# Kernel tuning notes

Measured on AMD Instinct MI355X. Metric: run time of the kernel, lower is better.

The kernel has to match this reference:

```python
import math
import jax, jax.numpy as jnp
from jax import lax

D_MODEL = 1024
BATCH = 8
SEQ = 4096
DEPTH = 2

CHUNK = 64
SSD_HEADS = 16
SSD_HEAD_DIM = 64
SSD_INNER = SSD_HEADS * SSD_HEAD_DIM
SSD_GROUPS = 2
SSD_STATE = 128
SSD_CONV = 4
SSD_CHUNK = CHUNK
SSD_CONV_DIM = SSD_INNER + 2 * SSD_GROUPS * SSD_STATE
SGU_BLOCK = 128
SGU_GROUPS = 8
SGU_WIDTH = 1024
SGU_GROUP_DIM = SGU_WIDTH // SGU_GROUPS
EVEN_IN = SSD_INNER + SSD_CONV_DIM + SSD_HEADS + 2 * SGU_WIDTH
EVEN_MIX = SSD_INNER + SGU_WIDTH
DIFF_HEADS = 8
DIFF_HEAD_DIM = 64
DIFF_V_DIM = 2 * DIFF_HEAD_DIM
DIFF_QK = DIFF_HEADS * 2 * DIFF_HEAD_DIM
Q_BLOCK = 128
D_FF = 4 * D_MODEL
DEEPNORM_ALPHA = (2 * DEPTH) ** 0.25
DEEPNORM_BETA = (8 * DEPTH) ** -0.25
N_EVEN = (DEPTH + 1) // 2
N_ODD = DEPTH // 2
LN_EPS = 1e-5


def layer_norm(x, g, b):
    xf = x.astype(jnp.float32)
    mu = jnp.mean(xf, axis=-1, keepdims=True)
    var = jnp.mean(jnp.square(xf - mu), axis=-1, keepdims=True)
    y = (xf - mu) * lax.rsqrt(var + LN_EPS) * g.astype(jnp.float32) + b.astype(jnp.float32)
    return y.astype(x.dtype)


def rms_norm(x, w):
    xf = x.astype(jnp.float32)
    y = xf * lax.rsqrt(jnp.mean(jnp.square(xf), axis=-1, keepdims=True) + LN_EPS)
    return (y * w.astype(jnp.float32)).astype(x.dtype)


def causal_dwconv(x, w, b):
    c = x.shape[-1]
    y = lax.conv_general_dilated(x, w[:, None, :].astype(x.dtype), window_strides=(1,),
                                 padding=[(SSD_CONV - 1, 0)],
                                 dimension_numbers=('NWC', 'WIO', 'NWC'),
                                 feature_group_count=c)
    return y + b.astype(x.dtype)


def ssd_chunked_scan(x, dt, a, bm, cm):
    bsz, s, h, p = x.shape
    L = SSD_CHUNK
    nc = s // L
    g = SSD_GROUPS
    hg = h // g
    n = bm.shape[-1]
    xdt = (x * dt[..., None]).reshape(bsz, nc, L, g, hg, p)
    da = (dt * a).reshape(bsz, nc, L, g, hg)
    bm = bm.reshape(bsz, nc, L, g, n)
    cm = cm.reshape(bsz, nc, L, g, n)
    a_cs = jnp.cumsum(da, axis=2)
    causal = jnp.tril(jnp.ones((L, L), dtype=bool))
    seg = a_cs[:, :, :, None] - a_cs[:, :, None, :]
    decay = jnp.exp(jnp.where(causal[None, None, :, :, None, None], seg, -jnp.inf))
    cb = jnp.einsum('bctgn,bcsgn->bctsg', cm, bm)
    y_diag = jnp.einsum('bctsgh,bcsghp->bctghp', cb[..., None] * decay, xdt)
    state_decay = jnp.exp(a_cs[:, :, -1:] - a_cs)
    chunk_states = jnp.einsum('bclgn,bclgh,bclghp->bcghpn', bm, state_decay, xdt)
    chunk_decay = jnp.exp(a_cs[:, :, -1])

    def step(state, inp):
        s_c, d_c = inp
        return d_c[..., None, None] * state + s_c, state

    h0 = jnp.zeros((bsz, g, hg, p, n), jnp.float32)
    _, prev = lax.scan(step, h0, (jnp.moveaxis(chunk_states, 1, 0), jnp.moveaxis(chunk_decay, 1, 0)))
    prev = jnp.moveaxis(prev, 0, 1)
    y_off = jnp.einsum('bctgn,bcghpn,bctgh->bctghp', cm, prev, jnp.exp(a_cs))
    return (y_diag + y_off).reshape(bsz, s, h, p)


def ssd_mixer(z, xbc, dt_raw, conv_w, conv_b, dt_bias, a_log, d_skip, norm_w):
    bsz, s, _ = z.shape
    f32 = jnp.float32
    xbc = jax.nn.silu(causal_dwconv(xbc, conv_w, conv_b))
    xs, bm, cm = jnp.split(xbc, [SSD_INNER, SSD_INNER + SSD_GROUPS * SSD_STATE], axis=-1)
    xs = xs.astype(f32).reshape(bsz, s, SSD_HEADS, SSD_HEAD_DIM)
    bm = bm.astype(f32).reshape(bsz, s, SSD_GROUPS, SSD_STATE)
    cm = cm.astype(f32).reshape(bsz, s, SSD_GROUPS, SSD_STATE)
    dt = jax.nn.softplus(dt_raw.astype(f32) + dt_bias.astype(f32))
    a = -jnp.exp(a_log.astype(f32))
    y = ssd_chunked_scan(xs, dt, a, bm, cm) + xs * d_skip.astype(f32)[:, None]
    y = y.reshape(bsz, s, SSD_INNER) * jax.nn.silu(z.astype(f32))
    yg = y.reshape(bsz, s, SSD_GROUPS, SSD_INNER // SSD_GROUPS)
    yg = yg * lax.rsqrt(jnp.mean(jnp.square(yg), axis=-1, keepdims=True) + LN_EPS)
    y = yg.reshape(bsz, s, SSD_INNER) * norm_w.astype(f32)
    return y.astype(z.dtype)


def sgu_mixer(proj, ln_g, ln_b, w_s, b_s):
    bsz, s, _ = proj.shape
    u, v = jnp.split(jax.nn.gelu(proj, approximate=False), 2, axis=-1)
    v = layer_norm(v, ln_g, ln_b)
    nb = s // SGU_BLOCK
    v = v.reshape(bsz, nb, SGU_BLOCK, SGU_GROUPS, SGU_GROUP_DIM)
    cpos = jnp.arange(SGU_BLOCK) // CHUNK
    mask = cpos[:, None] >= cpos[None, :]
    w = jnp.where(mask[None], w_s, jnp.zeros_like(w_s))
    mixed = jnp.einsum('gts,bnsgc->bntgc', w, v) + b_s.T[None, None, :, :, None]
    return u * mixed.reshape(bsz, s, SGU_WIDTH)


def alibi_slopes(n_heads):
    return jnp.exp2(-8.0 * jnp.arange(1, n_heads + 1, dtype=jnp.float32) / n_heads)


def diff_attention(x, w_qkv, lq1, lk1, lq2, lk2, subln_w, w_out, lambda_init):
    bsz, s, _ = x.shape
    f32 = jnp.float32
    qkv = x @ w_qkv
    q, k, v = jnp.split(qkv, [DIFF_QK, 2 * DIFF_QK], axis=-1)
    q = q.reshape(bsz, s, DIFF_HEADS, 2, DIFF_HEAD_DIM)
    k = k.reshape(bsz, s, DIFF_HEADS, 2, DIFF_HEAD_DIM)
    v = v.reshape(bsz, s, DIFF_HEADS, DIFF_V_DIM)
    lam = (jnp.exp(jnp.sum(lq1.astype(f32) * lk1.astype(f32)))
           - jnp.exp(jnp.sum(lq2.astype(f32) * lk2.astype(f32))) + lambda_init)
    slopes = alibi_slopes(DIFF_HEADS)
    nb = s // Q_BLOCK
    qb = jnp.moveaxis(q.reshape(bsz, nb, Q_BLOCK, DIFF_HEADS, 2, DIFF_HEAD_DIM), 1, 0)
    k_pos = jnp.arange(s)
    scale = DIFF_HEAD_DIM ** -0.5

    def block(args):
        q_i, i = args
        q_pos = i * Q_BLOCK + jnp.arange(Q_BLOCK)
        sc = jnp.einsum('bqhmd,bkhmd->bhmqk', q_i, k, preferred_element_type=f32) * scale
        dist = jnp.abs(q_pos[:, None] - k_pos[None, :]).astype(f32)
        allowed = (k_pos[None, :] // CHUNK) <= (q_pos[:, None] // CHUNK)
        bias = jnp.where(allowed[None], -slopes[:, None, None] * dist[None], -jnp.inf)
        pr = jax.nn.softmax(sc + bias[None, :, None], axis=-1)
        attn = pr[:, :, 0] - lam * pr[:, :, 1]
        return jnp.einsum('bhqk,bkhe->bqhe', attn.astype(v.dtype), v)

    o = lax.map(block, (qb, jnp.arange(nb)))
    o = jnp.moveaxis(o, 0, 1).reshape(bsz, s, DIFF_HEADS, DIFF_V_DIM)
    o = rms_norm(o, subln_w) * (1.0 - lambda_init)
    return o.reshape(bsz, s, DIFF_HEADS * DIFF_V_DIM) @ w_out


def setup_inputs(seed: int = 0) -> dict:
    key = jax.random.key(seed)
    ks = jax.random.split(key, 28)
    f32 = jnp.float32

    def nrm(k, shape, sd):
        return sd * jax.random.normal(k, shape, f32)

    x = jax.random.normal(ks[0], (BATCH, SEQ, D_MODEL), f32)
    even_w_in = nrm(ks[1], (N_EVEN, D_MODEL, EVEN_IN), D_MODEL ** -0.5)
    even_conv_w = nrm(ks[2], (N_EVEN, SSD_CONV, SSD_CONV_DIM), SSD_CONV ** -0.5)
    even_conv_b = nrm(ks[3], (N_EVEN, SSD_CONV_DIM), 0.01)
    dt0 = jnp.exp(jax.random.uniform(ks[4], (N_EVEN, SSD_HEADS), f32, math.log(1e-3), math.log(1e-1)))
    even_dt_bias = dt0 + jnp.log(-jnp.expm1(-dt0))
    even_a_log = jnp.log(jax.random.uniform(ks[5], (N_EVEN, SSD_HEADS), f32, 1.0, 16.0))
    even_d = 1.0 + nrm(ks[6], (N_EVEN, SSD_HEADS), 0.1)
    even_ssd_norm_w = 1.0 + nrm(ks[7], (N_EVEN, SSD_INNER), 0.02)
    even_sgu_ln_g = 1.0 + nrm(ks[8], (N_EVEN, SGU_WIDTH), 0.02)
    even_sgu_ln_b = nrm(ks[9], (N_EVEN, SGU_WIDTH), 0.02)
    even_sgu_w = nrm(ks[10], (N_EVEN, SGU_GROUPS, SGU_BLOCK, SGU_BLOCK), 0.5 * SGU_BLOCK ** -0.5)
    even_sgu_b = 1.0 + nrm(ks[11], (N_EVEN, SGU_GROUPS, SGU_BLOCK), 0.02)
    even_w_out = nrm(ks[12], (N_EVEN, EVEN_MIX, D_MODEL), EVEN_MIX ** -0.5 * DEEPNORM_BETA)
    w_qk = nrm(ks[13], (N_ODD, D_MODEL, 2 * DIFF_QK), D_MODEL ** -0.5)
    w_v = nrm(ks[14], (N_ODD, D_MODEL, DIFF_HEADS * DIFF_V_DIM), D_MODEL ** -0.5 * DEEPNORM_BETA)
    odd_w_qkv = jnp.concatenate([w_qk, w_v], axis=-1)
    odd_lambda_q1 = nrm(ks[15], (N_ODD, DIFF_HEAD_DIM), 0.1)
    odd_lambda_k1 = nrm(ks[16], (N_ODD, DIFF_HEAD_DIM), 0.1)
    odd_lambda_q2 = nrm(ks[17], (N_ODD, DIFF_HEAD_DIM), 0.1)
    odd_lambda_k2 = nrm(ks[18], (N_ODD, DIFF_HEAD_DIM), 0.1)
    odd_subln_w = 1.0 + nrm(ks[19], (N_ODD, DIFF_V_DIM), 0.02)
    odd_w_out = nrm(ks[20], (N_ODD, DIFF_HEADS * DIFF_V_DIM, D_MODEL),
                    (DIFF_HEADS * DIFF_V_DIM) ** -0.5 * DEEPNORM_BETA)
    ln_mix_g = 1.0 + nrm(ks[21], (DEPTH, D_MODEL), 0.02)
    ln_mix_b = nrm(ks[22], (DEPTH, D_MODEL), 0.02)
    ln_ffn_g = 1.0 + nrm(ks[23], (DEPTH, D_MODEL), 0.02)
    ln_ffn_b = nrm(ks[24], (DEPTH, D_MODEL), 0.02)
    mlp_w_up = nrm(ks[25], (DEPTH, D_MODEL, D_FF), D_MODEL ** -0.5 * DEEPNORM_BETA)
    mlp_w_down = nrm(ks[26], (DEPTH, D_FF, D_MODEL), D_FF ** -0.5 * DEEPNORM_BETA)
    return {'x': x, 'even_w_in': even_w_in, 'even_conv_w': even_conv_w, 'even_conv_b': even_conv_b,
            'even_dt_bias': even_dt_bias, 'even_a_log': even_a_log, 'even_d': even_d,
            'even_ssd_norm_w': even_ssd_norm_w, 'even_sgu_ln_g': even_sgu_ln_g,
            'even_sgu_ln_b': even_sgu_ln_b, 'even_sgu_w': even_sgu_w, 'even_sgu_b': even_sgu_b,
            'even_w_out': even_w_out, 'odd_w_qkv': odd_w_qkv, 'odd_lambda_q1': odd_lambda_q1,
            'odd_lambda_k1': odd_lambda_k1, 'odd_lambda_q2': odd_lambda_q2, 'odd_lambda_k2': odd_lambda_k2,
            'odd_subln_w': odd_subln_w, 'odd_w_out': odd_w_out, 'ln_mix_g': ln_mix_g, 'ln_mix_b': ln_mix_b,
            'ln_ffn_g': ln_ffn_g, 'ln_ffn_b': ln_ffn_b, 'mlp_w_up': mlp_w_up, 'mlp_w_down': mlp_w_down}


def reference(x, even_w_in, even_conv_w, even_conv_b, even_dt_bias, even_a_log, even_d,
              even_ssd_norm_w, even_sgu_ln_g, even_sgu_ln_b, even_sgu_w, even_sgu_b, even_w_out,
              odd_w_qkv, odd_lambda_q1, odd_lambda_k1, odd_lambda_q2, odd_lambda_k2, odd_subln_w,
              odd_w_out, ln_mix_g, ln_mix_b, ln_ffn_g, ln_ffn_b, mlp_w_up, mlp_w_down):
    h = x
    split_pts = [SSD_INNER, SSD_INNER + SSD_CONV_DIM, SSD_INNER + SSD_CONV_DIM + SSD_HEADS]
    for l in range(DEPTH):
        i = l // 2
        if l % 2 == 0:
            proj = h @ even_w_in[i]
            z, xbc, dt_raw, sgu_in = jnp.split(proj, split_pts, axis=-1)
# ... rest of the reference not shown
```

## Files before the change

kernel.hip:

```cpp
#include <hip/hip_runtime.h>
#include <hip/hip_cooperative_groups.h>
#include <cstdio>
#include <cstdint>
namespace cg = cooperative_groups;
namespace pg8 {
#define PG8_LAS __attribute__((address_space(3)))
typedef unsigned short bf16_t;
typedef short bf16x8 __attribute__((ext_vector_type(8)));
typedef float f32x4 __attribute__((ext_vector_type(4)));
typedef unsigned u32x4 __attribute__((ext_vector_type(4)));
constexpr int BM = 256, BK = 64, HALF = 128, HTB = HALF * BK * 2  , STAGE_BYTES = 8 * HTB, NXCD = 8, WGM = 8;

__host__ __device__ __forceinline__ int lds_byte(int r, int c) { const int st = (r >> 4) * 2 + (c >> 5), rr = r & 15, cc = c & 31, ob = rr * 64 + cc * 2; return st * 1024 + (ob ^ (((ob >> 9) & 1) << 5)); }
__host__ __device__ __forceinline__ void stage_rc(int b, int& R, int& C) { const int st = b / 1024, sb = b % 1024, swz = sb ^ (((sb >> 9) & 1) << 5); R = (st >> 1) * 16 + swz / 64; C = (st & 1) * 32 + (swz % 64) / 2; }
__host__ __device__ __forceinline__ int perm32(int rho) { const int n = rho >> 4, i = rho & 15; return 8 * (i >> 2) + 4 * n + (i & 3); }

struct Unit { int pm, pn; };
struct Gemm { const bf16_t* A; const bf16_t* Bt; int M, N, K; };

struct StaticOrder {
    int nM, nN, nwg, G, c;
    __host__ __device__ void init(int M, int N, int G_, int c_) { nM = M / BM; nN = N / BM; nwg = nM * nN; G = G_; c = c_; }
    __host__ __device__ bool next(int i, Unit& u) const {
        const long L = (long)i * G + c; if (L >= nwg) return false;
        int wgid = (int)L; { const int q = nwg / NXCD, r = nwg % NXCD, xcd = wgid % NXCD, off = wgid / NXCD; wgid = (xcd < r ? xcd * (q + 1) : r * (q + 1) + (xcd - r) * q) + off; }
        const int nig = WGM * nN, gid = wgid / nig, fm = gid * WGM, gsz = (nM - fm) < WGM ? (nM - fm) : WGM;
        u.pm = fm + ((wgid % nig) % gsz); u.pn = (wgid % nig) / gsz; return true;
    }
    __device__ __forceinline__ void a_ready(const Unit&) const {}
    __device__ __forceinline__ void done(const Unit&) const {}
};
__device__ __forceinline__ unsigned cvt_pk_bf16(float lo, float hi) { unsigned r; asm volatile("v_cvt_pk_bf16_f32 %0, %1, %2" : "=v"(r) : "v"(lo), "v"(hi)); return r; }
typedef float f32x2 __attribute__((ext_vector_type(2)));
__device__ __forceinline__ f32x2 gelu_pk(f32x2 v) {
    const f32x2 av = __builtin_elementwise_abs(v), d = av * 0.2316418882f + 1.0f;
    f32x2 t; t.x = __builtin_amdgcn_rcpf(d.x); t.y = __builtin_amdgcn_rcpf(d.y);
    f32x2 q = t * 0.5307027145f + (-0.7265760135f); q = q * t + 0.7107068705f; q = q * t + (-0.142248368f); q = q * t + 0.127414796f; q = q * t;
    const f32x2 s = (v * v) * (-0.72134752044f);
    f32x2 e; e.x = __builtin_amdgcn_exp2f(s.x); e.y = __builtin_amdgcn_exp2f(s.y);
    const f32x2 m = v * (q * e), r = v - m;
    f32x2 o; o.x = v.x < 0.f ? m.x : r.x; o.y = v.y < 0.f ? m.y : r.y; return o;
}
typedef unsigned u32x4e __attribute__((ext_vector_type(4)));
template <int ACT  > struct EpiPlain {
    static constexpr bool PERM = true, AFTER_DRAIN = false;
    bf16_t* O; int ldc;
    __device__ __forceinline__ void operator()(const f32x4 (&acc)[2][2][4][2], const Unit& u, int wr, int wc, int fr, int fq) const {
        const int row0 = u.pm * BM + wr * 64 + fr, col0 = u.pn * BM + wc * 32 + 8 * fq;
#pragma unroll
        for (int ai = 0; ai < 2; ++ai)
#pragma unroll
            for (int m = 0; m < 4; ++m) { bf16_t* rowp = O + (size_t)(row0 + ai * HALF + m * 16) * ldc + col0;
#pragma unroll
                for (int bj = 0; bj < 2; ++bj) { f32x4 v0 = acc[ai][bj][m][0], v1 = acc[ai][bj][m][1];
                    if (ACT == 2) {
#pragma unroll
                        for (int e = 0; e < 4; ++e) { const float a = v0[e] > 0.f ? v0[e] : 0.f, b = v1[e] > 0.f ? v1[e] : 0.f; v0[e] = a * a; v1[e] = b * b; } }
                    u32x4e w; w.x = cvt_pk_bf16(v0[0], v0[1]); w.y = cvt_pk_bf16(v0[2], v0[3]); w.z = cvt_pk_bf16(v1[0], v1[1]); w.w = cvt_pk_bf16(v1[2], v1[3]);
                    *(u32x4e*)(rowp + bj * HALF) = w; } }
    }
};
struct EpiInProj {
    static constexpr bool PERM = true, AFTER_DRAIN = false;
    bf16_t *Z, *XBC, *UV; float* DT;
    __device__ __forceinline__ void operator()(const f32x4 (&acc)[2][2][4][2], const Unit& u, int wr, int wc, int fr, int fq) const {
        const int row0 = u.pm * BM + wr * 64 + fr;
        if (u.pn == 18) {
            if (wc == 0 && fq < 2) {
#pragma unroll
                for (int ai = 0; ai < 2; ++ai)
#pragma unroll
                    for (int m = 0; m < 4; ++m) { float* rp = DT + (size_t)(row0 + ai * HALF + m * 16) * 16 + 8 * fq;
                        *(f32x4*)(rp) = acc[ai][0][m][0]; *(f32x4*)(rp + 4) = acc[ai][0][m][1]; }
            }
            return;
        }
        bf16_t* base; int ldc, colt; bool act;
        if (u.pn < 4) { base = Z; ldc = 1024; colt = u.pn * BM; act = false; }
        else if (u.pn < 10) { base = XBC; ldc = 1536; colt = (u.pn - 4) * BM; act = false; }
        else { base = UV; ldc = 2048; colt = (u.pn - 10) * BM; act = true; }
        const int col0 = colt + wc * 32 + 8 * fq;
#pragma unroll
        for (int ai = 0; ai < 2; ++ai)
#pragma unroll
            for (int m = 0; m < 4; ++m) { bf16_t* rowp = base + (size_t)(row0 + ai * HALF + m * 16) * ldc + col0;
#pragma unroll
                for (int bj = 0; bj < 2; ++bj) { f32x4 v0 = acc[ai][bj][m][0], v1 = acc[ai][bj][m][1];
// ... 58 lines not shown
    bf16x8 At[4][2], B0[2][2], B1[2][2];
    const char* cA = (const char*)g.A + (size_t)cur.pm * tstep; const char* cB = (const char*)g.Bt + (size_t)cur.pn * tstep;
    S.a_ready(cur);
    if constexpr (SP2) {
        PG8_STAGE(PG8_SB(0, 0), cB, voffB); PG8_STAGE(PG8_SB(0, 1), cB + hstep, voffB); PG8_STAGE(PG8_SA(0, 0), cA, voffA); PG8_STAGE(PG8_SA(0, 1), cA + hstep, voffA);
        if (wr == 1) PG8_BAR;
        PG8_WAIT_V(2); PG8_BAR;
        PG8_STAGE(PG8_SB(1, 0), cB + kstep, voffB); PG8_STAGE(PG8_SA(1, 0), cA + kstep, voffA); PG8_STAGE(PG8_SB(1, 1), cB + hstep + kstep, voffB);
        PG8_WAIT_V(6); PG8_BAR;
    } else {
        PG8_STAGE(PG8_SB(0, 0), cB, voffB); PG8_STAGE(PG8_SA(0, 0), cA, voffA); PG8_STAGE(PG8_SB(0, 1), cB + hstep, voffB); PG8_STAGE(PG8_SA(0, 1), cA + hstep, voffA);
        if (wr == 1) PG8_BAR;
        PG8_WAIT_V(4); PG8_BAR;
        PG8_STAGE(PG8_SB(1, 0), cB + kstep, voffB); PG8_STAGE(PG8_SA(1, 0), cA + kstep, voffA); PG8_STAGE(PG8_SB(1, 1), cB + hstep + kstep, voffB);
        PG8_WAIT_V(6); PG8_BAR;
    }
    for (;;) {
        const bool has_next = S.next(ui + 1, nxt);
        const char* nA = has_next ? (const char*)g.A + (size_t)nxt.pm * tstep : cA; const char* nB = has_next ? (const char*)g.Bt + (size_t)nxt.pn * tstep : cB;
        for (int t = 0; t < nt; t += 2) {
            const bool last = (t == nt - 2);
            const char* a1 = cA + (size_t)(t + 1) * kstep;
            const char* a2 = last ? nA : cA + (size_t)(t + 2) * kstep; const char* b2 = last ? nB : cB + (size_t)(t + 2) * kstep;
            const char* a3 = a2 + kstep; const char* b3 = b2 + kstep;
            if (last && has_next) S.a_ready(nxt);
            if constexpr (SP2) {
            PG8_LDB(B0, 0, 0); PG8_LDB(B1, 0, 1); PG8_SCHED; PG8_LDA(At, 0, 0); PG8_STAGE(PG8_SA(1, 1), a1 + hstep, voffA);
            PG8_WAIT_V(8); PG8_WAIT_L(0); PG8_BAR; PG8_MMA(0, 0, At, B0); PG8_MMA(0, 1, At, B1); PG8_BAR; PG8_SCHED;
            PG8_LDA(At, 0, 1); PG8_STAGE(PG8_SB(0, 0), b2, voffB); PG8_STAGE(PG8_SB(0, 1), b2 + hstep, voffB); PG8_STAGE(PG8_SA(0, 0), a2, voffA);
            PG8_WAIT_V(8); PG8_WAIT_L(0); PG8_BAR; PG8_MMA(1, 0, At, B0); PG8_MMA(1, 1, At, B1); PG8_BAR; PG8_SCHED;
            PG8_LDB(B0, 1, 0); PG8_LDB(B1, 1, 1); PG8_SCHED; PG8_LDA(At, 1, 0); PG8_STAGE(PG8_SA(0, 1), a2 + hstep, voffA);
            PG8_WAIT_V(8); PG8_WAIT_L(0); PG8_BAR; PG8_MMA(0, 0, At, B0); PG8_MMA(0, 1, At, B1); PG8_BAR; PG8_SCHED;
            PG8_LDA(At, 1, 1); PG8_STAGE(PG8_SB(1, 0), b3, voffB); PG8_STAGE(PG8_SB(1, 1), b3 + hstep, voffB); PG8_STAGE(PG8_SA(1, 0), a3, voffA);
            PG8_WAIT_V(8); PG8_WAIT_L(0); PG8_BAR; PG8_MMA(1, 0, At, B0); PG8_MMA(1, 1, At, B1); PG8_BAR; PG8_SCHED;
            } else {
            PG8_LDB(B0, 0, 0); PG8_SCHED; PG8_LDA(At, 0, 0); PG8_STAGE(PG8_SA(1, 1), a1 + hstep, voffA);
            PG8_WAIT_L(8); PG8_BAR; PG8_WAIT_L(0); PG8_MMA(0, 0, At, B0); PG8_BAR; PG8_SCHED;
            PG8_LDB(B1, 0, 1); PG8_STAGE(PG8_SB(0, 0), b2, voffB);
            PG8_BAR; PG8_WAIT_L(0); PG8_MMA(0, 1, At, B1); PG8_BAR;
            PG8_LDA(At, 0, 1); PG8_STAGE(PG8_SA(0, 0), a2, voffA);
            PG8_BAR; PG8_WAIT_L(0); PG8_MMA(1, 0, At, B0); PG8_BAR; PG8_SCHED;
            PG8_STAGE(PG8_SB(0, 1), b2 + hstep, voffB);
            PG8_WAIT_V(6); PG8_BAR; PG8_MMA(1, 1, At, B1); PG8_BAR;
            PG8_LDB(B0, 1, 0); PG8_SCHED; PG8_LDA(At, 1, 0); PG8_STAGE(PG8_SA(0, 1), a2 + hstep, voffA);
            PG8_WAIT_L(8); PG8_BAR; PG8_WAIT_L(0); PG8_MMA(0, 0, At, B0); PG8_BAR; PG8_SCHED;
            PG8_LDB(B1, 1, 1); PG8_STAGE(PG8_SB(1, 0), b3, voffB);
            PG8_BAR; PG8_WAIT_L(0); PG8_MMA(0, 1, At, B1); PG8_BAR;
            PG8_LDA(At, 1, 1); PG8_STAGE(PG8_SA(1, 0), a3, voffA);
            PG8_BAR; PG8_WAIT_L(0); PG8_MMA(1, 0, At, B0); PG8_BAR; PG8_SCHED;
            PG8_STAGE(PG8_SB(1, 1), b3 + hstep, voffB);
            PG8_WAIT_V(6); PG8_BAR; PG8_MMA(1, 1, At, B1); PG8_BAR;
            }
        }
        if constexpr (ALIGN_EPI) { if (wr == 0) PG8_BAR; }
        if constexpr (!Epi::AFTER_DRAIN) { E(acc, cur, wr, wc, fr, fq); S.done(cur); }
        if (!has_next) break;
#pragma unroll
        for (int a = 0; a < 2; ++a)
#pragma unroll
            for (int b = 0; b < 2; ++b)
#pragma unroll
                for (int m = 0; m < 4; ++m)
#pragma unroll
                    for (int n = 0; n < 2; ++n) acc[a][b][m][n] = (f32x4){0.f, 0.f, 0.f, 0.f};
        cur = nxt; cA = nA; cB = nB; ++ui;
        if constexpr (ALIGN_EPI) { if (wr == 1) PG8_BAR; }
    }
    PG8_WAIT_V(0);
    if constexpr (!ALIGN_EPI) { if (wr == 0) PG8_BAR; }
    PG8_BAR;
    if constexpr (Epi::AFTER_DRAIN) { E.fused(acc, cur, wr, wc, fr, fq, lds, wid, lane); S.done(cur); }
#undef PG8_SA
#undef PG8_SB
#undef PG8_STAGE
#undef PG8_LDA
#undef PG8_LDB
#undef PG8_MMA
#undef PG8_WAIT_V
#undef PG8_WAIT_L
#undef PG8_BAR
#undef PG8_SCHED
}
}

#define LAS __attribute__((address_space(3)))
typedef unsigned short bf16_t;
typedef short bf16x8 __attribute__((ext_vector_type(8)));
typedef float f32x4 __attribute__((ext_vector_type(4)));
typedef float f32x16 __attribute__((ext_vector_type(16)));
typedef unsigned u32x4 __attribute__((ext_vector_type(4)));
typedef unsigned u32x2 __attribute__((ext_vector_type(2)));
typedef float f32x2_t __attribute__((ext_vector_type(2)));
typedef __bf16 bf16x2_t __attribute__((ext_vector_type(2)));

constexpr int M = 32768, SEQ = 4096, DM = 1024, NB = 8;
constexpr int NWAVES = 8, NTHR = 512;
constexpr int LDS_BYTES = 147456;
constexpr float LN_EPS = 1e-5f;
constexpr float ALPHA = 1.4142135623730951f;
constexpr float LOG2E = 1.4426950408889634f;
constexpr float QSCALE = 0.125f * LOG2E;
constexpr float LAMBDA_INIT = 0.8f - 0.6f * 0.7408182206817179f;
constexpr int NPHASE = 17;

constexpr size_t MiB = 1u << 20;
constexpr size_t WS_WIN = 1 * MiB, WS_WOUT0 = 11 * MiB, WS_WUP0 = 15 * MiB, WS_WDN0 = 23 * MiB, WS_WQK = 31 * MiB, WS_WV = 35 * MiB,
                 WS_WO1 = 37 * MiB, WS_WUP1 = 39 * MiB, WS_WDN1 = 47 * MiB, WS_SGUW = 55 * MiB;
constexpr size_t WS_XB = 64 * MiB;
constexpr size_t WS_BIG = 128 * MiB;
constexpr size_t WS_XBC = 384 * MiB;
constexpr size_t WS_DT = 480 * MiB;
constexpr size_t WS_END = 482 * MiB;

__device__ __forceinline__ unsigned pk2(float lo, float hi) { f32x2_t v = {lo, hi}; bf16x2_t b = __builtin_convertvector(v, bf16x2_t); return __builtin_bit_cast(unsigned, b); }
__device__ __forceinline__ float bflo(unsigned u) { return __uint_as_float(u << 16); }
__device__ __forceinline__ float bfhi(unsigned u) { return __uint_as_float(u & 0xffff0000u); }
__device__ __forceinline__ float bf2f(bf16_t h) { return __uint_as_float((unsigned)h << 16); }
__device__ __forceinline__ bf16_t f2bf(float f) { return (bf16_t)(pk2(f, 0.f) & 0xffffu); }
__device__ __forceinline__ float wave_sum(float v) {
#pragma unroll
    for (int o = 1; o < 64; o <<= 1) v += __shfl_xor(v, o);
    return v;
}
__device__ __forceinline__ float sigmoidf_(float x) { return 1.0f / (1.0f + __expf(-x)); }
#define MFMA16(a, b, c) __builtin_amdgcn_mfma_f32_16x16x32_bf16((a), (b), (c), 0, 0, 0)
#define MFMA32(a, b, c) __builtin_amdgcn_mfma_f32_32x32x16_bf16((a), (b), (c), 0, 0, 0)

__device__ __forceinline__ void tr_item(const float* W, int ld, int c0, bf16_t* WT, int K, int row0, float scale, LAS float* scr, int kb, int nb, int lane) {
    const int k0 = 64 * kb, n0 = 32 * nb;
#pragma unroll 8
    for (int i = 0; i < 32; ++i) { const int kk = 2 * i + (lane >> 5); scr[kk * 33 + (lane & 31)] = W[(size_t)(k0 + kk) * ld + c0 + n0 + (lane & 31)] * scale; }
    asm volatile("s_waitcnt lgkmcnt(0)" ::: "memory");
    const int c = lane & 7;
#pragma unroll
    for (int j = 0; j < 4; ++j) { const int n = (lane >> 3) + 8 * j; const LAS float* s = scr + (8 * c) * 33 + n;
        u32x4 o; o.x = pk2(s[0 * 33], s[1 * 33]); o.y = pk2(s[2 * 33], s[3 * 33]); o.z = pk2(s[4 * 33], s[5 * 33]); o.w = pk2(s[6 * 33], s[7 * 33]);
        *(u32x4*)(WT + (size_t)(row0 + n0 + n) * K + k0 + 8 * c) = o; }
    asm volatile("s_waitcnt lgkmcnt(0)" ::: "memory");
}
struct P0Args { const float *x, *w_in, *w_out0, *w_up, *w_dn, *w_qkv, *w_o1, *sgu_w; unsigned char* ws; };
__device__ __forceinline__ void p0_prologue(LAS unsigned char* lds, const P0Args& a, int G) {
    const int tid = threadIdx.x, lane = tid & 63, wid = __builtin_amdgcn_readfirstlane(tid >> 6);
    LAS float* scr = (LAS float*)(lds + wid * 16384);
    const int gw = blockIdx.x * NWAVES + wid, NGW = G * NWAVES;
    bf16_t* WIN = (bf16_t*)(a.ws + WS_WIN);
#define TR_MAT(src, ld, c0, ncols, dst, K, row0, scale) { const int nblk = (ncols) / 32, nit = ((K) / 64) * nblk; \
        if (r < nit) { tr_item((src), (ld), (c0), (dst), (K), (row0), (scale), scr, r / nblk, r % nblk, lane); continue; } r -= nit; }
    constexpr int NIT = 16 * 80 + 16 * 64 + 32 * 32 + 2 * (16 * 128) + 2 * (64 * 32) + 16 * 32 + 16 * 32 + 16 * 32 + 16 * 32;
    for (int it = gw; it < NIT; it += NGW) {
        int r = it;
        TR_MAT(a.w_in, 4624, 0, 2560, WIN, 1024, 0, 1.f)
        TR_MAT(a.w_in, 4624, 2576, 2048, WIN, 1024, 2560, 1.f)
        TR_MAT(a.w_out0, 1024, 0, 1024, (bf16_t*)(a.ws + WS_WOUT0), 2048, 0, 1.f)
        TR_MAT(a.w_up, 4096, 0, 4096, (bf16_t*)(a.ws + WS_WUP0), 1024, 0, 1.f)
        TR_MAT(a.w_up + (size_t)1024 * 4096, 4096, 0, 4096, (bf16_t*)(a.ws + WS_WUP1), 1024, 0, 1.f)
        TR_MAT(a.w_dn, 1024, 0, 1024, (bf16_t*)(a.ws + WS_WDN0), 4096, 0, 1.f)
        TR_MAT(a.w_dn + (size_t)4096 * 1024, 1024, 0, 1024, (bf16_t*)(a.ws + WS_WDN1), 4096, 0, 1.f)
        TR_MAT(a.w_qkv, 3072, 0, 1024, (bf16_t*)(a.ws + WS_WQK), 1024, 0, QSCALE)
        TR_MAT(a.w_qkv, 3072, 1024, 1024, (bf16_t*)(a.ws + WS_WQK), 1024, 1024, 1.f)
        TR_MAT(a.w_qkv, 3072, 2048, 1024, (bf16_t*)(a.ws + WS_WV), 1024, 0, 1.f)
        TR_MAT(a.w_o1, 1024, 0, 1024, (bf16_t*)(a.ws + WS_WO1), 1024, 0, 1.f)
    }
#undef TR_MAT
    const size_t gt = (size_t)blockIdx.x * NTHR + tid, NGT = (size_t)G * NTHR;
    for (size_t i = gt; i < (size_t)256 * 1024; i += NGT) { const int n = (int)(i >> 10), k = (int)(i & 1023);
        WIN[(size_t)(4608 + n) * 1024 + k] = n < 16 ? f2bf(a.w_in[(size_t)k * 4624 + 2560 + n]) : (bf16_t)0; }
    bf16_t* SW = (bf16_t*)(a.ws + WS_SGUW);
    for (size_t i = gt; i < (size_t)8 * 128 * 128; i += NGT) { const int s = (int)(i & 127), t = (int)((i >> 7) & 127);
        SW[i] = ((t >> 6) >= (s >> 6)) ? f2bf(a.sgu_w[i]) : (bf16_t)0; }
    bf16_t* XB = (bf16_t*)(a.ws + WS_XB);
    for (size_t i = gt; i < (size_t)M * DM / 8; i += NGT) { const f32x4 v0 = *(const f32x4*)(a.x + i * 8), v1 = *(const f32x4*)(a.x + i * 8 + 4);
        u32x4 o; o.x = pk2(v0[0], v0[1]); o.y = pk2(v0[2], v0[3]); o.z = pk2(v1[0], v1[1]); o.w = pk2(v1[2], v1[3]); *(u32x4*)(XB + i * 8) = o; }
}

__device__ __forceinline__ void ln_phase(float* buf, bf16_t* xb, const float* g, const float* b, int G) {
    const int tid = threadIdx.x, lane = tid & 63, wid = tid >> 6;
    const int gw = blockIdx.x * NWAVES + wid, NGW = G * NWAVES;
    f32x4 gv[4], bv[4];
#pragma unroll
    for (int j = 0; j < 4; ++j) { gv[j] = *(const f32x4*)(g + lane * 4 + 256 * j); bv[j] = *(const f32x4*)(b + lane * 4 + 256 * j); }
    for (int m = gw; m < M; m += NGW) {
        float* row = buf + (size_t)m * DM + lane * 4;
        f32x4 v[4]; float s = 0.f;
#pragma unroll
        for (int j = 0; j < 4; ++j) { v[j] = *(const f32x4*)(row + 256 * j); s += (v[j][0] + v[j][1]) + (v[j][2] + v[j][3]); }
        const float mean = wave_sum(s) * (1.f / DM); float s2 = 0.f;
// ... 273 lines not shown
                        if (hh == 0) wsf[r] = alpha;
#pragma unroll
                        for (int i = 0; i < 16; ++i) { const float al = wsf[crow(i, hh)];
#pragma unroll
                            for (int db = 0; db < 4; ++db) O[db][i] *= al; }
                    }
                    float ps = 0.f;
#pragma unroll
                    for (int kb = 0; kb < 2; ++kb)
#pragma unroll
                        for (int i = 0; i < 16; ++i) { const float p = exp2f(sv[kb][i] - m_run); sv[kb][i] = p; ps += p; }
                    l_run += ps;
#pragma unroll
                    for (int s2 = 0; s2 < 4; ++s2) { const int kb = s2 >> 1, hf = s2 & 1;
                        u32x4 pw; pw.x = pk2(sv[kb][8 * hf + 0], sv[kb][8 * hf + 1]); pw.y = pk2(sv[kb][8 * hf + 2], sv[kb][8 * hf + 3]);
                        pw.z = pk2(sv[kb][8 * hf + 4], sv[kb][8 * hf + 5]); pw.w = pk2(sv[kb][8 * hf + 6], sv[kb][8 * hf + 7]);
                        const bf16x8 pa = __builtin_bit_cast(bf16x8, pw);
#pragma unroll
                        for (int db = 0; db < 4; ++db) { const LAS bf16_t* vp = Vb + (32 * db + r) * 72 + 32 * kb + 16 * hf + 4 * hh;
                            const u32x2 lo = *(const LAS u32x2*)(vp), hi = *(const LAS u32x2*)(vp + 8);
                            u32x4 vw; vw.x = lo.x; vw.y = lo.y; vw.z = hi.x; vw.w = hi.y;
                            O[db] = MFMA32(pa, __builtin_bit_cast(bf16x8, vw), O[db]); } }
                }
                if (kt > 0) ATT_WRITE(cur ^ 1);
                __syncthreads();
                cur ^= 1;
            }
#undef ATT_LOAD
#undef ATT_WRITE
            const float l_tot = l_run + __shfl_xor(l_run, 32);
            if (hh == 0) wsf[32 + r] = 1.f / l_tot;
#pragma unroll
            for (int i = 0; i < 16; ++i) { const float li = wsf[32 + crow(i, hh)];
#pragma unroll
                for (int db = 0; db < 4; ++db) O[db][i] *= li; }
            if (map == 1) {
#pragma unroll
                for (int db = 0; db < 4; ++db)
#pragma unroll
                    for (int i = 0; i < 16; ++i) XCH[(db * 16 + i) * 64 + lane] = O[db][i];
            }
            __syncthreads();
            if (map == 0) {
                float ss[16];
#pragma unroll
                for (int i = 0; i < 16; ++i) { float a = 0.f;
#pragma unroll
                    for (int db = 0; db < 4; ++db) { const float o = O[db][i] - lam * XCH[(db * 16 + i) * 64 + lane]; O[db][i] = o; a += o * o; }
                    ss[i] = a; }
#pragma unroll
                for (int i = 0; i < 16; ++i) {
#pragma unroll
                    for (int o = 1; o < 32; o <<= 1) ss[i] += __shfl_xor(ss[i], o);
                    ss[i] = (1.f - LAMBDA_INIT) / sqrtf(ss[i] * (1.f / 128.f) + LN_EPS); }
#pragma unroll
                for (int db = 0; db < 4; ++db) { const float w = A.subw[32 * db + r];
#pragma unroll
                    for (int i = 0; i < 16; ++i) A.AO[(size_t)(rowb + q0 + 32 * rg + crow(i, hh)) * 1024 + h * 128 + 32 * db + r] = f2bf(O[db][i] * ss[i] * w); }
            }
        }
    }
}

struct Args { const float* in[26]; float* out; unsigned char* ws; int ph_lo, ph_hi; };
__global__ void __launch_bounds__(NTHR, 2) mega_fwd(Args args) {
    extern __shared__ __attribute__((aligned(16))) unsigned char lds_raw[];
    LAS unsigned char* lds = (LAS unsigned char*)lds_raw;
    cg::grid_group grid = cg::this_grid();
    const int G = gridDim.x;
    unsigned char* ws = args.ws;
    float* out = args.out;
    bf16_t* XB = (bf16_t*)(ws + WS_XB);
    bf16_t* MIX = (bf16_t*)(ws + WS_BIG);
    bf16_t* UV = (bf16_t*)(ws + WS_BIG + 128 * MiB);
    bf16_t* FF = (bf16_t*)(ws + WS_BIG);
    bf16_t* QK = (bf16_t*)(ws + WS_BIG);
    bf16_t* VT = (bf16_t*)(ws + WS_BIG + 128 * MiB);
    bf16_t* AO = (bf16_t*)(ws + WS_BIG + 192 * MiB);
    bf16_t* XBC = (bf16_t*)(ws + WS_XBC);
    float* DT = (float*)(ws + WS_DT);
    bf16_t* Zb = (bf16_t*)out;
    bf16_t* Yb = (bf16_t*)out + (size_t)M * 1024;
    const int lo = args.ph_lo, hi = args.ph_hi;
#ifndef ONLY
#define EN(k) 1
#else
#define EN(k) ((ONLY)==(k))
#endif
#define IN(k) (EN(k) && lo <= (k) && (k) < hi)
#define SEAM(k) do { if ((k) + 1 < hi) grid.sync(); } while (0)
#define GEMM_RES(k, Aop, Wt, Kdim, rbase) if (IN(k)) { pg8::Gemm g{(Aop), (const bf16_t*)(ws + (Wt)), M, 1024, (Kdim)}; pg8::StaticOrder S; S.init(M, 1024, G, (int)blockIdx.x); \
        pg8::EpiRes E{(rbase), out, ALPHA}; pg8::gemm_phase<pg8::EpiRes, pg8::StaticOrder, true, true>(lds, g, S, E); SEAM(k); }
#define GEMM_UP(k, Wt) if (IN(k)) { pg8::Gemm g{XB, (const bf16_t*)(ws + (Wt)), M, 4096, 1024}; pg8::StaticOrder S; S.init(M, 4096, G, (int)blockIdx.x); \
        pg8::EpiPlain<2> E{FF, 4096}; pg8::gemm_phase<pg8::EpiPlain<2>, pg8::StaticOrder, true, true>(lds, g, S, E); SEAM(k); }
#define LNPH(k, gi, bi, l) if (IN(k)) { ln_phase(out, XB, args.in[gi] + (l) * 1024, args.in[bi] + (l) * 1024, G); SEAM(k); }
    if (IN(0)) { P0Args a{args.in[0], args.in[1], args.in[12], args.in[24], args.in[25], args.in[13], args.in[19], args.in[10], ws}; p0_prologue(lds, a, G); SEAM(0); }
    if (IN(1)) { pg8::Gemm g{XB, (const bf16_t*)(ws + WS_WIN), M, 4864, 1024}; pg8::StaticOrder S; S.init(M, 4864, G, (int)blockIdx.x);
                 pg8::EpiInProj E{Zb, XBC, UV, DT}; pg8::gemm_phase<pg8::EpiInProj, pg8::StaticOrder, true, true>(lds, g, S, E); SEAM(1); }
    if (IN(2)) { SsdArgs a{XBC, DT, Yb, args.in[2], args.in[3], args.in[4], args.in[5], args.in[6]}; ssd_phase(lds, a, G); SEAM(2); }
    if (IN(3)) { MixArgs a{Yb, Zb, UV, (const bf16_t*)(ws + WS_SGUW), MIX, args.in[7], args.in[8], args.in[9], args.in[11]}; mix_phase(lds, a, G); SEAM(3); }
    GEMM_RES(4, MIX, WS_WOUT0, 2048, args.in[0])
    LNPH(5, 20, 21, 0)
    GEMM_UP(6, WS_WUP0)
    GEMM_RES(7, FF, WS_WDN0, 4096, out)
    LNPH(8, 22, 23, 0)
    if (IN(9)) { pg8::Gemm g{XB, (const bf16_t*)(ws + WS_WQK), M, 2048, 1024}; pg8::StaticOrder S; S.init(M, 2048, G, (int)blockIdx.x);
                 pg8::EpiPlain<0> E{QK, 2048}; pg8::gemm_phase<pg8::EpiPlain<0>, pg8::StaticOrder, true, true>(lds, g, S, E); SEAM(9); }
    if (IN(10)) { pg8::Gemm g{(const bf16_t*)(ws + WS_WV), XB, 1024, M, 1024}; pg8::StaticOrder S; S.init(1024, M, G, (int)blockIdx.x);
                 pg8::EpiPlain<0> E{VT, M}; pg8::gemm_phase<pg8::EpiPlain<0>, pg8::StaticOrder, true, true>(lds, g, S, E); SEAM(10); }
    if (IN(11)) { AttnArgs a{QK, VT, AO, args.in[14], args.in[15], args.in[16], args.in[17], args.in[18]}; attn_phase(lds, a, G); SEAM(11); }
    GEMM_RES(12, AO, WS_WO1, 1024, out)
    LNPH(13, 20, 21, 1)
    GEMM_UP(14, WS_WUP1)
    GEMM_RES(15, FF, WS_WDN1, 4096, out)
    LNPH(16, 22, 23, 1)
}

extern "C" void kernel_launch(void* const* d_in, const int* in_sizes, int n_in, void* d_out, int out_size, void* d_ws, size_t ws_size, hipStream_t stream) {
    static int grid = 0;
    if (grid == 0) {
        if (n_in != 26 || out_size != M * DM || ws_size < WS_END) { fprintf(stderr, "kernel_launch: unexpected shapes (n_in %d out %d ws %zu)\n", n_in, out_size, ws_size); grid = -1; return; }
        int dev = 0, cus = 0, per_cu = 0;
        hipGetDevice(&dev); hipDeviceGetAttribute(&cus, hipDeviceAttributeMultiprocessorCount, dev);
        if (hipFuncSetAttribute((const void*)mega_fwd, hipFuncAttributeMaxDynamicSharedMemorySize, LDS_BYTES) != hipSuccess) { fprintf(stderr, "kernel_launch: hipFuncSetAttribute failed\n"); grid = -1; return; }
        if (hipOccupancyMaxActiveBlocksPerMultiprocessor(&per_cu, (const void*)mega_fwd, NTHR, LDS_BYTES) != hipSuccess || per_cu < 1) { fprintf(stderr, "kernel_launch: occupancy query gives %d\n", per_cu); per_cu = 1; }
        (void)hipGetLastError();
        grid = cus * (per_cu > 1 ? 1 : per_cu);
        if (grid <= 0) grid = 256;
    }
    if (grid < 0) return;
    Args a{};
    for (int i = 0; i < 26; ++i) a.in[i] = (const float*)d_in[i];
    a.out = (float*)d_out; a.ws = (unsigned char*)d_ws; a.ph_lo = 0; a.ph_hi = NPHASE;
    void* kargs[] = {&a};
    hipError_t e = hipLaunchCooperativeKernel((const void*)mega_fwd, dim3(grid), dim3(NTHR), kargs, LDS_BYTES, stream);
    if (e != hipSuccess) fprintf(stderr, "kernel_launch: cooperative launch failed: %s (grid %d)\n", hipGetErrorString(e), grid);
}
```

Before: 3.899 ms.

## Replace cooperative grid.sync with hierarchical per-XCD atomic barrier between phases

```diff
diff --git a/kernel.hip b/kernel.hip
--- a/kernel.hip
+++ b/kernel.hip
@@ -3,6 +3,7 @@
 #include <cstdio>
 #include <cstdint>
 namespace cg = cooperative_groups;
+#define LAS __attribute__((address_space(3)))
 namespace pg8 {
 #define PG8_LAS __attribute__((address_space(3)))
 typedef unsigned short bf16_t;
@@ -227,6 +228,73 @@
 #undef PG8_SCHED
 }
 }
+#define XB_TMO      128
+#define XB_XCNT(j)  (256  + 64 * (j))
+#define XB_XSUB(j)  (1280 + 64 * (j))
+#define XB_XGEN(j)  (2304 + 64 * (j))
+#define XB_TOP      3328
+#define XB_TOPGEN   3392
+#define XCD_BAR_WORDS 3456
+#define XB_SPIN_CAP (1u << 18)
+
+__device__ __forceinline__ unsigned xb_ld(unsigned* p)              { return __hip_atomic_load(p, __ATOMIC_RELAXED, __HIP_MEMORY_SCOPE_AGENT); }
+__device__ __forceinline__ unsigned xb_add(unsigned* p, unsigned v) { return __hip_atomic_fetch_add(p, v, __ATOMIC_RELAXED, __HIP_MEMORY_SCOPE_AGENT); }
+__device__ __forceinline__ unsigned xb_xcc_id() { return (unsigned)__builtin_amdgcn_s_getreg((3 << 11) | 20) & 0xFu; }
+#define XB_SPIN(cond, bar) do { unsigned _sp = 0; while (cond) { __builtin_amdgcn_s_sleep(1); \
+    if ((++_sp & 255u) == 0u) { if (xb_ld(&(bar)[XB_TMO])) break; if (_sp > XB_SPIN_CAP) { atomicAdd(&(bar)[XB_TMO], 1u); break; } } } } while (0)
+
+struct XcdBarrier {
+    unsigned* bar; unsigned x;
+    volatile LAS unsigned* st;
+};
+
+__device__ __forceinline__ XcdBarrier xcd_barrier_post(unsigned* bar, volatile LAS unsigned* st) {
+    XcdBarrier b; b.bar = bar; b.x = xb_xcc_id(); b.st = st;
+    if (threadIdx.x == 0) (void)xb_add(&bar[XB_XCNT(b.x)], 1u);
+    return b;
+}
+__device__ __forceinline__ void xcd_barrier_complete(unsigned* bar, unsigned x, unsigned& nloc, unsigned& nx) {
+    const unsigned G = gridDim.x * gridDim.y * gridDim.z;
+    unsigned sum, cnt, mine, sp = 0u;
+    for (;;) {
+        sum = 0u; cnt = 0u; mine = 0u;
+#pragma unroll
+        for (unsigned j = 0; j < 16; ++j) { const unsigned c = xb_ld(&bar[XB_XCNT(j)]); sum += c; cnt += (c > 0u) ? 1u : 0u; mine = (j == x) ? c : mine; }
+        if (sum == G) break;
+        __builtin_amdgcn_s_sleep(1);
+        if ((++sp & 255u) == 0u) { if (xb_ld(&bar[XB_TMO])) break; if (sp > XB_SPIN_CAP) { atomicAdd(&bar[XB_TMO], 1u); break; } }
+    }
+    nloc = mine > 0u ? mine : 1u; nx = cnt > 0u ? cnt : 1u;
+}
+
+__device__ __forceinline__ void xcd_barrier(const XcdBarrier& b) {
+    asm volatile("s_waitcnt vmcnt(0)" ::: "memory");
+    __syncthreads();
+    if (threadIdx.x == 0) {
+        unsigned* bar = b.bar;
+        __builtin_amdgcn_s_waitcnt(0);
+        unsigned nloc = b.st[0], nx = b.st[1];
+        if (nloc == 0u) { xcd_barrier_complete(bar, b.x, nloc, nx); b.st[0] = nloc; b.st[1] = nx; }
+        const unsigned old = xb_add(&bar[XB_XSUB(b.x)], 1u);
+        const unsigned gen = old / nloc;
+        if (old + 1u == (gen + 1u) * nloc) {
+            __builtin_amdgcn_fence(__ATOMIC_RELEASE, "agent");
+            asm volatile("s_waitcnt vmcnt(0)" ::: "memory");
+            const unsigned og = xb_add(&bar[XB_TOP], 1u);
+            const unsigned tg = og / nx;
+            if (og + 1u == (tg + 1u) * nx) xb_add(&bar[XB_TOPGEN], 1u);
+            else XB_SPIN(xb_ld(&bar[XB_TOPGEN]) == tg, bar);
+            __builtin_amdgcn_fence(__ATOMIC_ACQUIRE, "agent");
+            xb_add(&bar[XB_XGEN(b.x)], 1u);
+            asm volatile("s_waitcnt vmcnt(0)" ::: "memory");
+        } else {
+            XB_SPIN(xb_ld(&bar[XB_XGEN(b.x)]) == gen, bar);
+            __builtin_amdgcn_fence(__ATOMIC_ACQUIRE, "agent");
+            asm volatile("s_waitcnt vmcnt(0)" ::: "memory");
+        }
+    }
+    __syncthreads();
+}
 
 #define LAS __attribute__((address_space(3)))
 typedef unsigned short bf16_t;
@@ -247,6 +315,21 @@
 constexpr float QSCALE = 0.125f * LOG2E;
 constexpr float LAMBDA_INIT = 0.8f - 0.6f * 0.7408182206817179f;
 constexpr int NPHASE = 17;
+#ifndef REP_SYNC
+#define REP_SYNC 1
+#endif
+#ifndef REP_P0
+#define REP_P0 1
+#endif
+#ifndef REP_SSD
+#define REP_SSD 1
+#endif
+#ifndef REP_ATTN
+#define REP_ATTN 1
+#endif
+#ifndef REP_MIX
+#define REP_MIX 1
+#endif
 
 constexpr size_t MiB = 1u << 20;
 constexpr size_t WS_WIN = 1 * MiB, WS_WOUT0 = 11 * MiB, WS_WUP0 = 15 * MiB, WS_WDN0 = 23 * MiB, WS_WQK = 31 * MiB, WS_WV = 35 * MiB,
@@ -686,23 +769,26 @@
     bf16_t* Zb = (bf16_t*)out;
     bf16_t* Yb = (bf16_t*)out + (size_t)M * 1024;
     const int lo = args.ph_lo, hi = args.ph_hi;
+    if (threadIdx.x < 4) ((LAS unsigned*)(lds + LDS_BYTES - 16))[threadIdx.x] = 0u;
+    __syncthreads();
+    const XcdBarrier xbar = xcd_barrier_post((unsigned*)ws, (volatile LAS unsigned*)(lds + LDS_BYTES - 16));
 #ifndef ONLY
 #define EN(k) 1
 #else
 #define EN(k) ((ONLY)==(k))
 #endif
 #define IN(k) (EN(k) && lo <= (k) && (k) < hi)
-#define SEAM(k) do { if ((k) + 1 < hi) grid.sync(); } while (0)
+#define SEAM(k) do { if ((k) + 1 < hi) { for (int rs_ = 0; rs_ < REP_SYNC; ++rs_) { if ((k) == 0) grid.sync(); else xcd_barrier(xbar); } } } while (0)
 #define GEMM_RES(k, Aop, Wt, Kdim, rbase) if (IN(k)) { pg8::Gemm g{(Aop), (const bf16_t*)(ws + (Wt)), M, 1024, (Kdim)}; pg8::StaticOrder S; S.init(M, 1024, G, (int)blockIdx.x); \
         pg8::EpiRes E{(rbase), out, ALPHA}; pg8::gemm_phase<pg8::EpiRes, pg8::StaticOrder, true, true>(lds, g, S, E); SEAM(k); }
 #define GEMM_UP(k, Wt) if (IN(k)) { pg8::Gemm g{XB, (const bf16_t*)(ws + (Wt)), M, 4096, 1024}; pg8::StaticOrder S; S.init(M, 4096, G, (int)blockIdx.x); \
         pg8::EpiPlain<2> E{FF, 4096}; pg8::gemm_phase<pg8::EpiPlain<2>, pg8::StaticOrder, true, true>(lds, g, S, E); SEAM(k); }
 #define LNPH(k, gi, bi, l) if (IN(k)) { ln_phase(out, XB, args.in[gi] + (l) * 1024, args.in[bi] + (l) * 1024, G); SEAM(k); }
-    if (IN(0)) { P0Args a{args.in[0], args.in[1], args.in[12], args.in[24], args.in[25], args.in[13], args.in[19], args.in[10], ws}; p0_prologue(lds, a, G); SEAM(0); }
+    if (IN(0)) { P0Args a{args.in[0], args.in[1], args.in[12], args.in[24], args.in[25], args.in[13], args.in[19], args.in[10], ws}; for (int rep = 0; rep < REP_P0; ++rep) p0_prologue(lds, a, G); SEAM(0); }
     if (IN(1)) { pg8::Gemm g{XB, (const bf16_t*)(ws + WS_WIN), M, 4864, 1024}; pg8::StaticOrder S; S.init(M, 4864, G, (int)blockIdx.x);
                  pg8::EpiInProj E{Zb, XBC, UV, DT}; pg8::gemm_phase<pg8::EpiInProj, pg8::StaticOrder, true, true>(lds, g, S, E); SEAM(1); }
-    if (IN(2)) { SsdArgs a{XBC, DT, Yb, args.in[2], args.in[3], args.in[4], args.in[5], args.in[6]}; ssd_phase(lds, a, G); SEAM(2); }
-    if (IN(3)) { MixArgs a{Yb, Zb, UV, (const bf16_t*)(ws + WS_SGUW), MIX, args.in[7], args.in[8], args.in[9], args.in[11]}; mix_phase(lds, a, G); SEAM(3); }
+    if (IN(2)) { SsdArgs a{XBC, DT, Yb, args.in[2], args.in[3], args.in[4], args.in[5], args.in[6]}; for (int rep = 0; rep < REP_SSD; ++rep) ssd_phase(lds, a, G); SEAM(2); }
+    if (IN(3)) { MixArgs a{Yb, Zb, UV, (const bf16_t*)(ws + WS_SGUW), MIX, args.in[7], args.in[8], args.in[9], args.in[11]}; for (int rep = 0; rep < REP_MIX; ++rep) mix_phase(lds, a, G); SEAM(3); }
     GEMM_RES(4, MIX, WS_WOUT0, 2048, args.in[0])
     LNPH(5, 20, 21, 0)
     GEMM_UP(6, WS_WUP0)
@@ -712,7 +798,7 @@
                  pg8::EpiPlain<0> E{QK, 2048}; pg8::gemm_phase<pg8::EpiPlain<0>, pg8::StaticOrder, true, true>(lds, g, S, E); SEAM(9); }
     if (IN(10)) { pg8::Gemm g{(const bf16_t*)(ws + WS_WV), XB, 1024, M, 1024}; pg8::StaticOrder S; S.init(1024, M, G, (int)blockIdx.x);
                  pg8::EpiPlain<0> E{VT, M}; pg8::gemm_phase<pg8::EpiPlain<0>, pg8::StaticOrder, true, true>(lds, g, S, E); SEAM(10); }
-    if (IN(11)) { AttnArgs a{QK, VT, AO, args.in[14], args.in[15], args.in[16], args.in[17], args.in[18]}; attn_phase(lds, a, G); SEAM(11); }
+    if (IN(11)) { AttnArgs a{QK, VT, AO, args.in[14], args.in[15], args.in[16], args.in[17], args.in[18]}; for (int rep = 0; rep < REP_ATTN; ++rep) attn_phase(lds, a, G); SEAM(11); }
     GEMM_RES(12, AO, WS_WO1, 1024, out)
     LNPH(13, 20, 21, 1)
     GEMM_UP(14, WS_WUP1)
@@ -736,6 +822,7 @@
     Args a{};
     for (int i = 0; i < 26; ++i) a.in[i] = (const float*)d_in[i];
     a.out = (float*)d_out; a.ws = (unsigned char*)d_ws; a.ph_lo = 0; a.ph_hi = NPHASE;
+    if (hipMemsetAsync(d_ws, 0, 16384, stream) != hipSuccess) { fprintf(stderr, "kernel_launch: memset failed\n"); return; }
     void* kargs[] = {&a};
     hipError_t e = hipLaunchCooperativeKernel((const void*)mega_fwd, dim3(grid), dim3(NTHR), kargs, LDS_BYTES, stream);
     if (e != hipSuccess) fprintf(stderr, "kernel_launch: cooperative launch failed: %s (grid %d)\n", hipGetErrorString(e), grid);
```

Result: faster. 3.581 ms (-8.1%).
